# Kernel tuning notes

Measured on AMD Instinct MI355X. Metric: run time of the kernel, lower is better.

Reference implementation:

```python
import jax
import jax.numpy as jnp
from jax import lax

D_MODEL = 1024
BATCH = 8
SEQ = 4096
DEPTH = 2

GRID_W = 64
CTX_LEN = 256
NORM_EPS = 1e-6
N_MOD = 6

POOL_WINDOWS = (2, 4, 8, 16)
POOL_WIDTH = D_MODEL // 4
POOL_GROUP = POOL_WIDTH // len(POOL_WINDOWS)

MLA_HEADS = 8
MLA_NOPE = 64
MLA_ROPE = 32
MLA_V = 64
MLA_Q_RANK = 384
MLA_KV_RANK = 256
MLA_WIDTH = MLA_HEADS * MLA_V
Q_BLOCK = 128
ROPE_BASE = 10000.0

RWKV_HEAD = 64
RWKV_WIDTH = D_MODEL // 4
RWKV_HEADS = RWKV_WIDTH // RWKV_HEAD
DECAY_RANK = 64
AAA_RANK = 64
GATE_RANK = 128
RWKV_GN_EPS = 64e-5
RWKV_SIZES = (RWKV_WIDTH, RWKV_WIDTH, RWKV_WIDTH, DECAY_RANK, DECAY_RANK, AAA_RANK, AAA_RANK, GATE_RANK)
RWKV_IN = 3 * RWKV_WIDTH + 2 * DECAY_RANK + 2 * AAA_RANK + GATE_RANK

N_BRANCH = 3
IN_SIZES = (POOL_WIDTH, MLA_Q_RANK, MLA_KV_RANK, MLA_ROPE, RWKV_IN, N_BRANCH * D_MODEL)
IN_COLS = POOL_WIDTH + MLA_Q_RANK + MLA_KV_RANK + MLA_ROPE + RWKV_IN + N_BRANCH * D_MODEL
D_FF = 4 * D_MODEL


def split_cols(z, sizes):
    idx = []
    acc = 0
    for s in sizes[:-1]:
        acc += s
        idx.append(acc)
    return jnp.split(z, idx, axis=-1)


def rms_norm(x, g, eps=NORM_EPS):
    xf = x.astype(jnp.float32)
    y = xf * lax.rsqrt(jnp.mean(xf * xf, axis=-1, keepdims=True) + eps)
    return (y * g).astype(x.dtype)


def modulate(h, shift, scale):
    return h * (1.0 + scale) + shift


def axial_rope_tables(n_tokens):
    rows = n_tokens // GRID_W
    row = jnp.repeat(jnp.arange(rows), GRID_W).astype(jnp.float32)
    col = jnp.tile(jnp.arange(GRID_W), rows).astype(jnp.float32)
    n_freq = MLA_ROPE // 4
    inv_freq = jnp.power(ROPE_BASE, -jnp.arange(n_freq, dtype=jnp.float32) / n_freq)
    ang = jnp.concatenate([row[:, None] * inv_freq, col[:, None] * inv_freq], axis=-1)
    return jnp.cos(ang), jnp.sin(ang)


def apply_rope(x, cos, sin):
    half = MLA_ROPE // 2
    cos = cos.astype(x.dtype)
    sin = sin.astype(x.dtype)
    x1, x2 = x[..., :half], x[..., half:]
    return jnp.concatenate([x1 * cos - x2 * sin, x1 * sin + x2 * cos], axis=-1)


def pool_mixer(u, pool_w, pool_scale):
    B, L, _ = u.shape
    uf = u.astype(jnp.float32)
    csum = jnp.concatenate([jnp.zeros((B, 1, POOL_WIDTH), jnp.float32), jnp.cumsum(uf, axis=1)], axis=1)
    t = jnp.arange(L)
    groups = []
    for gi, win in enumerate(POOL_WINDOWS):
        sl = slice(gi * POOL_GROUP, (gi + 1) * POOL_GROUP)
        lo = jnp.clip(t - win // 2, 0, L)
        hi = jnp.clip(t + win // 2, 0, L)
        total = jnp.take(csum[..., sl], hi, axis=1) - jnp.take(csum[..., sl], lo, axis=1)
        mean = total / (hi - lo).astype(jnp.float32)[:, None]
        groups.append(mean - uf[..., sl])
    pooled = jnp.stack(groups, axis=2).astype(u.dtype)
    y = jnp.einsum('blgc,gcd->blgd', pooled, pool_w).reshape(B, L, POOL_WIDTH)
    return y * pool_scale


def mla_queries(q_c, p):
    B, L, _ = q_c.shape
    q = (rms_norm(q_c, p['mla_q_norm']) @ p['mla_w_uq']).reshape(B, L, MLA_HEADS, MLA_NOPE + MLA_ROPE)
    q_nope = rms_norm(q[..., :MLA_NOPE], p['qk_gain_q'][:MLA_NOPE])
    q_rope = rms_norm(q[..., MLA_NOPE:], p['qk_gain_q'][MLA_NOPE:])
    return q_nope, q_rope


def mla_keys(kv_c, k_r, p):
    B, L, _ = kv_c.shape
    kv = (rms_norm(kv_c, p['mla_kv_norm']) @ p['mla_w_ukv']).reshape(B, L, MLA_HEADS, MLA_NOPE + MLA_V)
    k_nope = rms_norm(kv[..., :MLA_NOPE], p['qk_gain_k'][:MLA_NOPE])
    v = kv[..., MLA_NOPE:]
    k_rope = rms_norm(k_r, p['qk_gain_k'][MLA_NOPE:])
    return k_nope, k_rope, v


def attend(qn, qr, kn, kr, v):
    s = jnp.einsum('bqhd,bkhd->bhqk', qn, kn) + jnp.einsum('bqhd,bkd->bhqk', qr, kr)
    s = s.astype(jnp.float32) * ((MLA_NOPE + MLA_ROPE) ** -0.5)
    prob = jax.nn.softmax(s, axis=-1)
    return jnp.einsum('bhqk,bkhd->bqhd', prob.astype(v.dtype), v)


def latent_attention(qn, qr, kn, kr, v):
    B, L, H, _ = qn.shape
    nb = L // Q_BLOCK

    def blocks(a):
        return jnp.moveaxis(a.reshape((B, nb, Q_BLOCK) + a.shape[2:]), 1, 0)

    out = lax.map(lambda q: attend(q[0], q[1], kn, kr, v), (blocks(qn), blocks(qr)))
    return jnp.moveaxis(out, 0, 1).reshape(B, L, H * MLA_V)


def bidir_shift(z, mu_prev, mu_next):
    zp = jnp.pad(z, ((0, 0), (1, 0), (0, 0)))[:, :-1]
    zn = jnp.pad(z, ((0, 0), (0, 1), (0, 0)))[:, 1:]
    return z + mu_prev * (zp - z) + mu_next * (zn - z)


def rwkv_prepare(z, p):
    B, L, _ = z.shape
    z = bidir_shift(z.astype(jnp.float32), p['rwkv_mu'][0], p['rwkv_mu'][1])
    r, k, v, wd_f, wd_b, ad_f, ad_b, gd = split_cols(z, RWKV_SIZES)

    def heads(t):
        return t.reshape(B, L, RWKV_HEADS, RWKV_HEAD).astype(jnp.float32)

    kk = heads(k * p['rwkv_kk'])
    kk = kk * lax.rsqrt(jnp.maximum(jnp.sum(kk * kk, axis=-1, keepdims=True), 1e-24))
    dirs = []
    for d, (wd, ad) in enumerate(((wd_f, ad_f), (wd_b, ad_b))):
        w_log = -jax.nn.softplus(-(p['rwkv_w0'][d] + jnp.tanh(wd) @ p['rwkv_w2'][d])) - 0.5
        decay = jnp.exp(-jnp.exp(w_log.astype(jnp.float32)))
        a = jax.nn.sigmoid(p['rwkv_a0'][d] + ad @ p['rwkv_a2'][d])
        k_d = k * (1.0 + (a - 1.0) * p['rwkv_ka'][d])
        a_h = heads(a)
        dirs.append((heads(decay), heads(k_d), -kk, kk * a_h))
    return heads(r), heads(v), gd, dirs


def rwkv7_scan(s0, r, decay, k, a_vec, b_vec, v, reverse, emit):
    def step(S, inp):
        r_t, w_t, k_t, a_t, b_t, v_t = inp
        sa = jnp.einsum('bhvk,bhk->bhv', S, a_t)
        S = S * w_t[:, :, None, :] + sa[..., None] * b_t[:, :, None, :] + v_t[..., None] * k_t[:, :, None, :]
        y = jnp.einsum('bhvk,bhk->bhv', S, r_t) if emit else None
        return S, y

    xs = tuple(jnp.moveaxis(t, 1, 0) for t in (r, decay, k, a_vec, b_vec, v))
    S, ys = lax.scan(step, s0, xs, reverse=reverse)
    return S, (jnp.moveaxis(ys, 0, 1) if emit else None)


def rwkv_readout(y, r, v, k_f, k_b, gd, p):
    B, L = y.shape[:2]
    mu = jnp.mean(y, axis=-1, keepdims=True)
    var = jnp.mean(jnp.square(y - mu), axis=-1, keepdims=True)
    yn = ((y - mu) * lax.rsqrt(var + RWKV_GN_EPS)).reshape(B, L, RWKV_WIDTH) * p['rwkv_ln_w'] + p['rwkv_ln_b']
    bonus = jnp.sum(r * (0.5 * (k_f + k_b)) * p['rwkv_rk'], axis=-1, keepdims=True) * v
    g = jax.nn.sigmoid(gd) @ p['rwkv_g2']
    return (yn + bonus.reshape(B, L, RWKV_WIDTH)) * g


def merge_branches(o_pool, o_mla, o_rwkv, gate_cols, p):
    g_pool, g_mla, g_rwkv = jnp.split(jax.nn.sigmoid(gate_cols), N_BRANCH, axis=-1)
    m = (g_pool * (o_pool @ p['w_br_pool'])
         + g_mla * (o_mla @ p['w_br_mla'])
         + g_rwkv * (o_rwkv @ p['w_br_rwkv']))
    return m @ p['w_o']


def mixer_sublayer(h_l, h_c, p, cos, sin, need_ctx):
    B, L, _ = h_l.shape
    Lc = h_c.shape[1]
    pool_l, qc_l, kvc_l, kr_l, rw_l, gate_l = split_cols(h_l @ p['w_in'], IN_SIZES)
    pool_c, qc_c, kvc_c, kr_c, rw_c, gate_c = split_cols(h_c @ p['w_in'], IN_SIZES)

    o_pool_l = pool_mixer(pool_l, p['pool_w'], p['pool_scale'])

    kn_c, krn_c, v_c = mla_keys(kvc_c, kr_c, p)
    kn_l, krn_l, v_l = mla_keys(kvc_l, kr_l, p)
    krn_l = apply_rope(krn_l, cos, sin)
    qn_l, qr_l = mla_queries(qc_l, p)
    qr_l = apply_rope(qr_l, cos[:, None, :], sin[:, None, :])
    o_mla_l = latent_attention(qn_l, qr_l,
                               jnp.concatenate([kn_l, kn_c], axis=1),
                               jnp.concatenate([krn_l, krn_c], axis=1),
                               jnp.concatenate([v_l, v_c], axis=1))

    r_c, vr_c, gd_c, dirs_c = rwkv_prepare(rw_c, p)
    r_l, vr_l, gd_l, dirs_l = rwkv_prepare(rw_l, p)
    s0 = jnp.zeros((B, RWKV_HEADS, RWKV_HEAD, RWKV_HEAD), jnp.float32)
    ys_l = []
    ys_c = []
    for d in range(2):
        rev = d == 1
        s_ctx, yc = rwkv7_scan(s0, r_c, *dirs_c[d], vr_c, rev, need_ctx)
        _, yl = rwkv7_scan(s_ctx, r_l, *dirs_l[d], vr_l, rev, True)
        ys_l.append(yl)
        ys_c.append(yc)
    o_rwkv_l = rwkv_readout(ys_l[0] + ys_l[1], r_l, vr_l, dirs_l[0][1], dirs_l[1][1], gd_l, p)

    out_l = merge_branches(o_pool_l, o_mla_l, o_rwkv_l, gate_l, p)
    if not need_ctx:
        return out_l, None

    o_pool_c = pool_mixer(pool_c, p['pool_w'], p['pool_scale'])
    qn_c, qr_c = mla_queries(qc_c, p)
    o_mla_c = attend(qn_c, qr_c, kn_c, krn_c, v_c).reshape(B, Lc, MLA_WIDTH)
    o_rwkv_c = rwkv_readout(ys_c[0] + ys_c[1], r_c, vr_c, dirs_c[0][1], dirs_c[1][1], gd_c, p)
    out_c = merge_branches(o_pool_c, o_mla_c, o_rwkv_c, gate_c, p)
    return out_l, out_c


def sq_relu_mlp(h, w1, w2):
    return jnp.square(jax.nn.relu(h @ w1)) @ w2


def setup_inputs(seed: int = 0) -> dict:
    key = jax.random.key(seed)
    keys = iter(jax.random.split(key, 48))

    def nrm(shape, scale):
        return scale * jax.random.normal(next(keys), shape, jnp.float32)

    D = D_MODEL
    return {
        'x': nrm((BATCH, SEQ, D), 1.0),
        'c': nrm((BATCH, D), 1.0),
# ... rest of the reference not shown
```

## Files before the change

### kernel.hip

```cpp
#include <hip/hip_runtime.h>
#include <hip/hip_cooperative_groups.h>
#include <stdint.h>
#include <cstdio>
namespace cg = cooperative_groups;

typedef unsigned short u16;
typedef __attribute__((ext_vector_type(8))) short bf16x8;
typedef __attribute__((ext_vector_type(4))) float f32x4;
typedef __attribute__((ext_vector_type(16))) float f32x16;
typedef __bf16 bf16x2_t __attribute__((ext_vector_type(2)));
typedef float float2_t __attribute__((ext_vector_type(2)));

#define DI __device__ __forceinline__

constexpr int D = 1024, NB = 8, L = 4096, LC = 256, LK = 4352;
constexpr int NTL = NB * L;
constexpr int NTC = NB * LC;
constexpr int NT = NTL + NTC;
constexpr int INC = 5152;
constexpr int ZA = 928;
constexpr int ZR = 1152;
constexpr int DFF = 4096;

constexpr size_t al256(size_t x) { return (x + 255) / 256 * 256; }
// ... 623 lines not shown
      z = bfhi(c0.x); zp = bfhi(cp.x); zn = bfhi(cn.x); out[1] = z + m0.y * (zp - z) + m1.y * (zn - z);
      z = bflo(c0.y); zp = bflo(cp.y); zn = bflo(cn.y); out[2] = z + m0.z * (zp - z) + m1.z * (zn - z);
      z = bfhi(c0.y); zp = bfhi(cp.y); zn = bfhi(cn.y); out[3] = z + m0.w * (zp - z) + m1.w * (zn - z);
    };
    auto product128 = [&](f32x4 (&ac)[4], const u16* W, int off) {
      bf16x8 aop[4][4];
#pragma unroll
      for (int ks = 0; ks < 4; ++ks)
#pragma unroll
        for (int ni = 0; ni < 4; ++ni) aop[ks][ni] = *(const bf16x8*)(W + (size_t)(wave * 64 + ni * 16 + lr) * 128 + ks * 32 + lq * 8);
#pragma unroll
      for (int ni = 0; ni < 4; ++ni) ac[ni] = f32x4{0.f, 0.f, 0.f, 0.f};
#pragma unroll
      for (int ks = 0; ks < 4; ++ks) {
        const bf16x8 bop = *(const bf16x8*)(TA + lr * TAL + off + ks * 32 + lq * 8);
#pragma unroll
        for (int ni = 0; ni < 4; ++ni) ac[ni] = __builtin_amdgcn_mfma_f32_16x16x32_bf16(aop[ks][ni], bop, ac[ni], 0, 0, 0);
      }
      __builtin_amdgcn_sched_barrier(0);
    };
    auto product64x2 = [&](f32x4 (&ac0)[4], f32x4 (&ac1)[4], const u16* W0, const u16* W1, int off0, int off1) {
      bf16x8 a0[2][4], a1[2][4];
#pragma unroll
      for (int ks = 0; ks < 2; ++ks)
#pragma unroll
        for (int ni = 0; ni < 4; ++ni) {
          a0[ks][ni] = *(const bf16x8*)(W0 + (size_t)(wave * 64 + ni * 16 + lr) * 64 + ks * 32 + lq * 8);
          a1[ks][ni] = *(const bf16x8*)(W1 + (size_t)(wave * 64 + ni * 16 + lr) * 64 + ks * 32 + lq * 8);
        }
#pragma unroll
      for (int ni = 0; ni < 4; ++ni) { ac0[ni] = f32x4{0.f, 0.f, 0.f, 0.f}; ac1[ni] = f32x4{0.f, 0.f, 0.f, 0.f}; }
#pragma unroll
      for (int ks = 0; ks < 2; ++ks) {
        const bf16x8 b0 = *(const bf16x8*)(TA + lr * TAL + off0 + ks * 32 + lq * 8);
        const bf16x8 b1 = *(const bf16x8*)(TA + lr * TAL + off1 + ks * 32 + lq * 8);
#pragma unroll
        for (int ni = 0; ni < 4; ++ni) {
          ac0[ni] = __builtin_amdgcn_mfma_f32_16x16x32_bf16(a0[ks][ni], b0, ac0[ni], 0, 0, 0);
          ac1[ni] = __builtin_amdgcn_mfma_f32_16x16x32_bf16(a1[ks][ni], b1, ac1[ni], 0, 0, 0);
        }
      }
      __builtin_amdgcn_sched_barrier(0);
    };
    float ss = 0.f;
#pragma unroll
    for (int ni = 0; ni < 4; ++ni) {
      const int ch = wave * 64 + ni * 16 + lq * 4;
      float kx[4]; shifted4(256 + ch, kx);
      const float4 kw = *(const float4*)(kkw + ch);
      const float a0 = kx[0] * kw.x, a1 = kx[1] * kw.y, a2 = kx[2] * kw.z, a3 = kx[3] * kw.w;
      ss += a0 * a0 + a1 * a1 + a2 * a2 + a3 * a3;
    }
    ss += __shfl_xor(ss, 16, 64); ss += __shfl_xor(ss, 32, 64);
    const float kinv = rsqrtf(fmaxf(ss, 1e-24f));
    {
      f32x4 ag[4];
      product128(ag, (const u16*)(wl + WO_RG2), 256);
#pragma unroll
      for (int ni = 0; ni < 4; ++ni) {
        const int ch = wave * 64 + ni * 16 + lq * 4;
        const size_t o = (size_t)row * 256 + ch;
        float rx[4], kx[4], vx[4];
        shifted4(ch, rx); shifted4(256 + ch, kx); shifted4(512 + ch, vx);
        const float4 kw = *(const float4*)(kkw + ch);
        *(uint2*)(sc + SA_R * (size_t)NT * 256 + o) = make_uint2(pack2(rx[0], rx[1]), pack2(rx[2], rx[3]));
        *(uint2*)(sc + SA_V * (size_t)NT * 256 + o) = make_uint2(pack2(vx[0], vx[1]), pack2(vx[2], vx[3]));
        *(uint2*)(sc + SA_KKN * (size_t)NT * 256 + o) = make_uint2(pack2(-kx[0] * kw.x * kinv, -kx[1] * kw.y * kinv), pack2(-kx[2] * kw.z * kinv, -kx[3] * kw.w * kinv));
        *(uint2*)(sc + SA_G * (size_t)NT * 256 + o) = make_uint2(pack2(ag[ni][0], ag[ni][1]), pack2(ag[ni][2], ag[ni][3]));
        __builtin_amdgcn_sched_barrier(0);
      }
    }
#pragma unroll 1
    for (int d = 0; d < 2; ++d) {
      f32x4 aw[4], aa[4];
      product64x2(aw, aa, (const u16*)(wl + WO_RW2) + (size_t)d * 256 * 64, (const u16*)(wl + WO_RA2) + (size_t)d * 256 * 64, d * 64, 128 + d * 64);
      u16* oOMW = sc + (d ? SA_OMWB : SA_OMWF) * (size_t)NT * 256;
      u16* oKD = sc + (d ? SA_KDB : SA_KDF) * (size_t)NT * 256;
      u16* oB = sc + (d ? SA_BB : SA_BF) * (size_t)NT * 256;
#pragma unroll
      for (int ni = 0; ni < 4; ++ni) {
        const int ch = wave * 64 + ni * 16 + lq * 4;
        const size_t o = (size_t)row * 256 + ch;
        float kx[4]; shifted4(256 + ch, kx);
        const float4 kw = *(const float4*)(kkw + ch);
        const float kkn[4] = {kx[0] * kw.x * kinv, kx[1] * kw.y * kinv, kx[2] * kw.z * kinv, kx[3] * kw.w * kinv};
        const float4 w0 = *(const float4*)(w0p + d * 256 + ch);
        const float4 a0 = *(const float4*)(a0p + d * 256 + ch);
        const float4 ka = *(const float4*)(kap + d * 256 + ch);
        const float w0a[4] = {w0.x, w0.y, w0.z, w0.w}, a0a[4] = {a0.x, a0.y, a0.z, a0.w}, kaa[4] = {ka.x, ka.y, ka.z, ka.w};
        float omw[4], kd[4], bb[4];
#pragma unroll
        for (int j = 0; j < 4; ++j) {
          const float xw = -(w0a[j] + aw[ni][j]);
          const float sp = fmaxf(xw, 0.f) + __logf(1.f + __expf(-fabsf(xw)));
          const float wlog = -sp - 0.5f;
          const float e = __expf(wlog);
          omw[j] = 1.f - __expf(-e);
          const float a = sigmoidf_(a0a[j] + aa[ni][j]);
          kd[j] = kx[j] * (1.f + (a - 1.f) * kaa[j]);
          bb[j] = kkn[j] * a;
        }
        *(uint2*)(oOMW + o) = make_uint2(pack2(omw[0], omw[1]), pack2(omw[2], omw[3]));
        *(uint2*)(oKD + o) = make_uint2(pack2(kd[0], kd[1]), pack2(kd[2], kd[3]));
        *(uint2*)(oB + o) = make_uint2(pack2(bb[0], bb[1]), pack2(bb[2], bb[3]));
        __builtin_amdgcn_sched_barrier(0);
      }
    }
  }
}

DI size_t qk_index(int m, int h) {
  const bool lat = m < NTL;
  const int b = lat ? m >> 12 : (m - NTL) >> 8;
  const int pos = lat ? m & 4095 : 4096 + ((m - NTL) & 255);
  return ((size_t)(b * 8 + h) * LK + pos) * 96;
}
DI void phase_qkv(const Params& p, int l, char* smem) {
  LAUNDER_IDS
  WAVE_COORDS
  const char* wl = p.ws + OFF_W + (size_t)l * W_LAYER;
  const u16* za = (const u16*)(p.ws + OFF_R2);
  const float* rsq0 = (const float*)(p.ws + OFF_RSQ); const float* rskv0 = (const float*)(p.ws + OFF_RSKV);
  u16* Qb = (u16*)(p.ws + OFF_R1); u16* Kb = (u16*)(p.ws + OFF_R1 + SZ_Q); u16* Vt = (u16*)(p.ws + OFF_R1 + 2 * SZ_Q);
  const float* rt0 = (const float*)(p.ws + OFF_ROPE);
  const float* gq0 = p.in[I_GQ] + l * 96; const float* gk0 = p.in[I_GK] + l * 96;
  const float QS = 0.10206207261596577f * 1.4426950408889634f;
  constexpr int NTM = NT / 256;
  for (int it = 0;; ++it) {
    int tm, tn;
    if (!tile_map(it, NTM, 6, blk__, gridDim.x, tm, tn)) break;
    f32x4 acc[8][4]; zero_accm<8, 4>(acc);
    {
      const int m0 = tm * 256, n0 = tn * 128;
      gemm256<8, 4>(acc, za + 256, ZA, (const u16*)(wl + WO_UQ), 384, 384, m0, n0, smem);
      EPI_BEGIN
      const float* gq = gq0; const float* rt = rt0; const float* rsq = rsq0;
      asm volatile("" : "+v"(gq), "+v"(rt), "+v"(rsq));
      const int nw = n0 + wc * 64;
#pragma unroll
      for (int mi = 0; mi < 8; ++mi) {
        __builtin_amdgcn_sched_barrier(0);
        const int m = m0 + wr * 128 + mi * 16 + lr;
        const float rs = rsq[m];
        if (nw < 512) {
          const int h = nw >> 6;
          float ss = 0.f;
#pragma unroll
          for (int ni = 0; ni < 4; ++ni)
#pragma unroll
            for (int j = 0; j < 4; ++j) { const float v = acc[mi][ni][j] * rs; ss += v * v; }
          ss += __shfl_xor(ss, 16, 64); ss += __shfl_xor(ss, 32, 64);
          const float f = rs * rsqrtf(ss * (1.f / 64.f) + 1e-6f) * QS;
          u16* dst = Qb + qk_index(m, h);
#pragma unroll
          for (int ni = 0; ni < 4; ++ni) {
            const int d = ni * 16 + lq * 4;
            const float4 g = *(const float4*)(gq + d);
            *(uint2*)(dst + d) = make_uint2(pack2(acc[mi][ni][0] * f * g.x, acc[mi][ni][1] * f * g.y), pack2(acc[mi][ni][2] * f * g.z, acc[mi][ni][3] * f * g.w));
          }
        } else {
          const bool lat = m < NTL;
          const int tt = m & 4095;
#pragma unroll
          for (int hh = 0; hh < 2; ++hh) {
            __builtin_amdgcn_sched_barrier(0);
            const int h = ((nw - 512) >> 5) + hh;
            float ss = 0.f;
#pragma unroll
            for (int ni = 0; ni < 2; ++ni)
#pragma unroll
              for (int j = 0; j < 4; ++j) { const float v = acc[mi][hh * 2 + ni][j] * rs; ss += v * v; }
            ss += __shfl_xor(ss, 16, 64); ss += __shfl_xor(ss, 32, 64);
            const float f = rs * rsqrtf(ss * (1.f / 32.f) + 1e-6f) * QS;
            const int i0 = lq * 4;
            const float4 g1 = *(const float4*)(gq + 64 + i0), g2 = *(const float4*)(gq + 80 + i0);
            const float g1a[4] = {g1.x, g1.y, g1.z, g1.w}, g2a[4] = {g2.x, g2.y, g2.z, g2.w};
            float o1[4], o2[4];
#pragma unroll
            for (int j = 0; j < 4; ++j) {
              const float x1 = acc[mi][hh * 2][j] * f * g1a[j], x2 = acc[mi][hh * 2 + 1][j] * f * g2a[j];
              float cs = 1.f, sn = 0.f;
              if (lat) {
                const int i = i0 + j;
                const int pp = i < 8 ? (tt >> 6) : (tt & 63);
                cs = rt[(pp * 8 + (i & 7)) * 2]; sn = rt[(pp * 8 + (i & 7)) * 2 + 1];
              }
              o1[j] = x1 * cs - x2 * sn; o2[j] = x1 * sn + x2 * cs;
            }
            u16* dst = Qb + qk_index(m, h) + 64;
            *(uint2*)(dst + i0) = make_uint2(pack2(o1[0], o1[1]), pack2(o1[2], o1[3]));
            *(uint2*)(dst + 16 + i0) = make_uint2(pack2(o2[0], o2[1]), pack2(o2[2], o2[3]));
          }
        }
      }
      EPI_END
    }
  }
  __builtin_amdgcn_sched_barrier(0);
  for (int it = 0;; ++it) {
    int tm, tn;
    if (!tile_map(it, NTM, 8, blk__, gridDim.x, tm, tn)) break;
    f32x4 acc[8][4]; zero_accm<8, 4>(acc);
    {
      const int h = tn, m0 = tm * 256, n0 = h * 128;
      gemm256<8, 4>(acc, za + 640, ZA, (const u16*)(wl + WO_UKV), 256, 256, m0, n0, smem);
      EPI_BEGIN
      const float* gk = gk0; const float* rskv = rskv0;
      asm volatile("" : "+v"(gk), "+v"(rskv));
#pragma unroll
      for (int mi = 0; mi < 8; ++mi) {
        __builtin_amdgcn_sched_barrier(0);
        const int m = m0 + wr * 128 + mi * 16 + lr;
        const float rs = rskv[m];
        if (wc == 0) {
          float ss = 0.f;
#pragma unroll
          for (int ni = 0; ni < 4; ++ni)
#pragma unroll
            for (int j = 0; j < 4; ++j) { const float v = acc[mi][ni][j] * rs; ss += v * v; }
          ss += __shfl_xor(ss, 16, 64); ss += __shfl_xor(ss, 32, 64);
          const float f = rs * rsqrtf(ss * (1.f / 64.f) + 1e-6f);
          u16* dst = Kb + qk_index(m, h);
#pragma unroll
          for (int ni = 0; ni < 4; ++ni) {
            const int d = ni * 16 + lq * 4;
            const float4 g = *(const float4*)(gk + d);
            *(uint2*)(dst + d) = make_uint2(pack2(acc[mi][ni][0] * f * g.x, acc[mi][ni][1] * f * g.y), pack2(acc[mi][ni][2] * f * g.z, acc[mi][ni][3] * f * g.w));
          }
          *(uint4*)(dst + 64 + lq * 8) = *(const uint4*)((const u16*)(p.ws + OFF_KR) + (size_t)m * 32 + lq * 8);
        } else {
          const bool lat = m < NTL;
          const int b = lat ? m >> 12 : (m - NTL) >> 8;
          const int pos = lat ? m & 4095 : 4096 + ((m - NTL) & 255);
          u16* dst = Vt + (size_t)(b * 8 + h) * 64 * LK + pos + (size_t)(lq * 4) * LK;
#pragma unroll
          for (int ni = 0; ni < 4; ++ni) {
            asm volatile("" : "+v"(dst));
#pragma unroll
            for (int j = 0; j < 4; ++j) dst[j * LK] = f2bf(acc[mi][ni][j] * rs);
            dst += 16 * LK;
          }
        }
      }
      EPI_END
    }
  }
}

DI int scan_row(int b, int dir, int s) {
  if (s < LC) return NTL + b * LC + (dir ? LC - 1 - s : s);
  const int t = s - LC;
  return b * L + (dir ? L - 1 - t : t);
}
DI void phase_scan(const Params& p, char* smem) {
  LAUNDER_IDS
  const int blk = blk__;
  if (blk >= 256) return;
  const int tid = tid__, lane = tid & 63, wave = tid >> 6, kq = lane & 15, rg = lane >> 4;
  const int chain = (blk & 7) + 8 * (blk >> 5), quarter = (blk >> 3) & 3;
  const int b = chain >> 3, h = (chain >> 1) & 3, dir = chain & 1;
  const u16* sc = (const u16*)(p.ws + OFF_R3);
  const size_t AS = (size_t)NT * 256;
  const u16* aOMW = sc + (dir ? SA_OMWB : SA_OMWF) * AS;
  const u16* aKD = sc + (dir ? SA_KDB : SA_KDF) * AS;
  const u16* aB = sc + (dir ? SA_BB : SA_BF) * AS;
  const u16* aKKN = sc + SA_KKN * AS;
  const u16* aR = sc + SA_R * AS;
  const u16* aV = sc + SA_V * AS;
  u16* Y = (u16*)(p.ws + OFF_R2) + (dir ? AS : 0);
  constexpr int CH = 16, BSZ = 5 * CH * 64 + CH * 16;
  float* buf = (float*)smem;
  const int st_ld = tid >> 4, k4 = (tid & 15) * 4;
  const int vrow = quarter * 16 + wave * 4 + rg;
  uint2 g0, g1, g2, g3, g4; u16 gv;
#define SCAN_GLOAD(CHUNK) do { \
    const int row_ = scan_row(b, dir, (CHUNK) * CH + st_ld); \
    const size_t o_ = (size_t)row_ * 256 + h * 64 + k4; \
    g0 = *(const uint2*)(aOMW + o_); g1 = *(const uint2*)(aKD + o_); g2 = *(const uint2*)(aB + o_); g3 = *(const uint2*)(aKKN + o_); g4 = *(const uint2*)(aR + o_); \
    gv = aV[(size_t)row_ * 256 + h * 64 + quarter * 16 + (tid & 15)]; } while (0)
#define SCAN_LSTORE(BI) do { \
    float* bb_ = buf + (BI) * BSZ + st_ld * 64 + k4; \
    *(float4*)(bb_ + 0 * CH * 64) = make_float4(1.f - bflo(g0.x), 1.f - bfhi(g0.x), 1.f - bflo(g0.y), 1.f - bfhi(g0.y)); \
    *(float4*)(bb_ + 1 * CH * 64) = make_float4(bflo(g1.x), bfhi(g1.x), bflo(g1.y), bfhi(g1.y)); \
    *(float4*)(bb_ + 2 * CH * 64) = make_float4(bflo(g2.x), bfhi(g2.x), bflo(g2.y), bfhi(g2.y)); \
    *(float4*)(bb_ + 3 * CH * 64) = make_float4(bflo(g3.x), bfhi(g3.x), bflo(g3.y), bfhi(g3.y)); \
    *(float4*)(bb_ + 4 * CH * 64) = make_float4(bflo(g4.x), bfhi(g4.x), bflo(g4.y), bfhi(g4.y)); \
    buf[(BI) * BSZ + 5 * CH * 64 + st_ld * 16 + (tid & 15)] = bf2f(gv); } while (0)
  float2_t S01 = {0.f, 0.f}, S23 = {0.f, 0.f};
  __builtin_amdgcn_s_setprio(3);
  __syncthreads();
  SCAN_GLOAD(0); SCAN_LSTORE(0);
  __syncthreads();
  constexpr int NCH = LK / CH;
  for (int c = 0; c < NCH; ++c) {
    if (c + 1 < NCH) SCAN_GLOAD(c + 1);
    const float* bb = buf + (c & 1) * BSZ;
    const int rowbase = scan_row(b, dir, c * CH);
    const int rstep = dir ? -1 : 1;
    const float* bl = bb + kq * 4;
    const float* bv = bb + 5 * CH * 64 + wave * 4 + rg;
    float4 fw = *(const float4*)(bl + 0 * CH * 64), fk = *(const float4*)(bl + 1 * CH * 64), fb = *(const float4*)(bl + 2 * CH * 64),
           fa = *(const float4*)(bl + 3 * CH * 64), fr = *(const float4*)(bl + 4 * CH * 64);
    float vv = bv[0];
    float ysel = 0.f;
#pragma unroll
    for (int s = 0; s < CH; ++s) {
      const float2_t a01 = {fa.x, fa.y}, a23 = {fa.z, fa.w};
      const float2_t w01 = {fw.x, fw.y}, w23 = {fw.z, fw.w}, k01 = {fk.x, fk.y}, k23 = {fk.z, fk.w}, b01 = {fb.x, fb.y}, b23 = {fb.z, fb.w};
      const float2_t r01 = {fr.x, fr.y}, r23 = {fr.z, fr.w};
      const float2_t vv2 = {vv, vv};
      if (s + 1 < CH) {
        fw = *(const float4*)(bl + 0 * CH * 64 + (s + 1) * 64); fk = *(const float4*)(bl + 1 * CH * 64 + (s + 1) * 64); fb = *(const float4*)(bl + 2 * CH * 64 + (s + 1) * 64);
        fa = *(const float4*)(bl + 3 * CH * 64 + (s + 1) * 64); fr = *(const float4*)(bl + 4 * CH * 64 + (s + 1) * 64);
        vv = bv[(s + 1) * 16];
      }
      float2_t t2 = S01 * a01; t2 = S23 * a23 + t2;
      const float sa = rowsum16(t2.x + t2.y);
      const float2_t sa2 = {sa, sa};
      float2_t u01 = vv2 * k01; u01 = sa2 * b01 + u01; S01 = S01 * w01 + u01;
      float2_t u23 = vv2 * k23; u23 = sa2 * b23 + u23; S23 = S23 * w23 + u23;
      float2_t y2 = S01 * r01; y2 = S23 * r23 + y2;
      const float y = rowsum16(y2.x + y2.y);
      ysel = (kq == s) ? y : ysel;
    }
    Y[(size_t)(rowbase + rstep * kq) * 256 + h * 64 + vrow] = f2bf(ysel);
    if (c + 1 < NCH) SCAN_LSTORE((c + 1) & 1);
    __syncthreads();
  }
  __builtin_amdgcn_s_setprio(0);
#undef SCAN_GLOAD
#undef SCAN_LSTORE
}

constexpr int KSL = 104, VSL = 68;
template <int B0>
DI bf16x8 pack8(const f32x16& v) {
  uint4 pw;
  pw.x = pack2(v[B0 + 0], v[B0 + 1]); pw.y = pack2(v[B0 + 2], v[B0 + 3]); pw.z = pack2(v[B0 + 4], v[B0 + 5]); pw.w = pack2(v[B0 + 6], v[B0 + 7]);
  return __builtin_bit_cast(bf16x8, pw);
}
DI void pv_step(f32x16& o0, f32x16& o1, const u16* Vc, int r32, int kb, bf16x8 pf) {
  {
    const uint2 lo = *(const uint2*)(Vc + r32 * VSL + kb), hi2 = *(const uint2*)(Vc + r32 * VSL + kb + 8);
    const bf16x8 va = __builtin_bit_cast(bf16x8, make_uint4(lo.x, lo.y, hi2.x, hi2.y));
    o0 = __builtin_amdgcn_mfma_f32_32x32x16_bf16(va, pf, o0, 0, 0, 0);
  }
  {
    const uint2 lo = *(const uint2*)(Vc + (32 + r32) * VSL + kb), hi2 = *(const uint2*)(Vc + (32 + r32) * VSL + kb + 8);
    const bf16x8 va = __builtin_bit_cast(bf16x8, make_uint4(lo.x, lo.y, hi2.x, hi2.y));
    o1 = __builtin_amdgcn_mfma_f32_32x32x16_bf16(va, pf, o1, 0, 0, 0);
  }
}
DI void attn_item(const Params& p, int item, char* smem) {
  LAUNDER_IDS
  const int tid = tid__, lane = tid & 63, wave = tid >> 6, r32 = lane & 31, hi = lane >> 5;
  int bh, qpos0, key0, nkt, orow0;
  if (item < 2048) { bh = item >> 5; const int qb = item & 31; qpos0 = qb * 128; key0 = 0; nkt = LK / 64; orow0 = (bh >> 3) * L + qpos0; }
  else { const int it = item - 2048; bh = it >> 1; const int qb = it & 1; qpos0 = 4096 + qb * 128; key0 = 4096; nkt = LC / 64; orow0 = NTL + (bh >> 3) * LC + qb * 128; }
  const int h = bh & 7;
  const u16* Qp = (const u16*)(p.ws + OFF_R1) + ((size_t)bh * LK + qpos0 + wave * 32 + r32) * 96 + hi * 8;
  const u16* Kp = (const u16*)(p.ws + OFF_R1 + SZ_Q) + ((size_t)bh * LK + key0) * 96;
  const u16* Vp = (const u16*)(p.ws + OFF_R1 + 2 * SZ_Q) + (size_t)bh * 64 * LK + key0;
  u16* Ks = (u16*)smem;
  u16* Vs = Ks + 2 * 64 * KSL;
  bf16x8 qr[6];
#pragma unroll
  for (int d0 = 0; d0 < 6; ++d0) qr[d0] = *(const bf16x8*)(Qp + d0 * 16);
  uint4 sk0, sk1, sk2, sv0, sv1;
  const int kr0 = tid / 12, kc0 = tid - kr0 * 12, kr1 = (tid + 256) / 12, kc1 = (tid + 256) - kr1 * 12, kr2 = (tid + 512) / 12, kc2 = (tid + 512) - kr2 * 12;
  const int vd0 = tid >> 3, vc0 = tid & 7, vd1 = vd0 + 32;
#define gload(kt) do { \
    sk0 = *(const uint4*)(Kp + (size_t)((kt) * 64 + kr0) * 96 + kc0 * 8); sk1 = *(const uint4*)(Kp + (size_t)((kt) * 64 + kr1) * 96 + kc1 * 8); \
    sk2 = *(const uint4*)(Kp + (size_t)((kt) * 64 + kr2) * 96 + kc2 * 8); \
    sv0 = *(const uint4*)(Vp + (size_t)vd0 * LK + (kt) * 64 + vc0 * 8); sv1 = *(const uint4*)(Vp + (size_t)vd1 * LK + (kt) * 64 + vc0 * 8); } while (0)
#define lstore(bi) do { \
    *(uint4*)(Ks + (bi) * 64 * KSL + kr0 * KSL + kc0 * 8) = sk0; *(uint4*)(Ks + (bi) * 64 * KSL + kr1 * KSL + kc1 * 8) = sk1; *(uint4*)(Ks + (bi) * 64 * KSL + kr2 * KSL + kc2 * 8) = sk2; \
    { u16* dst = Vs + (bi) * 64 * VSL + vd0 * VSL + vc0 * 8; *(uint2*)dst = make_uint2(sv0.x, sv0.y); *(uint2*)(dst + 4) = make_uint2(sv0.z, sv0.w); } \
    { u16* dst = Vs + (bi) * 64 * VSL + vd1 * VSL + vc0 * 8; *(uint2*)dst = make_uint2(sv1.x, sv1.y); *(uint2*)(dst + 4) = make_uint2(sv1.z, sv1.w); } } while (0)
  f32x16 o0, o1;
#pragma unroll
  for (int i = 0; i < 16; ++i) { o0[i] = 0.f; o1[i] = 0.f; }
  float mrun = -1e30f, lrun = 0.f;
  __syncthreads();
  gload(0); lstore(0);
  __syncthreads();
  for (int kt = 0; kt < nkt; ++kt) {
    const int cur = kt & 1;
    if (kt + 1 < nkt) gload(kt + 1);
    const u16* Kc = Ks + cur * 64 * KSL;
    const u16* Vc = Vs + cur * 64 * VSL;
    f32x16 p0, p1;
#pragma unroll
    for (int i = 0; i < 16; ++i) { p0[i] = 0.f; p1[i] = 0.f; }
#pragma unroll
    for (int d0 = 0; d0 < 6; ++d0) {
      const bf16x8 a0 = *(const bf16x8*)(Kc + r32 * KSL + d0 * 16 + hi * 8);
      const bf16x8 a1 = *(const bf16x8*)(Kc + (32 + r32) * KSL + d0 * 16 + hi * 8);
      p0 = __builtin_amdgcn_mfma_f32_32x32x16_bf16(a0, qr[d0], p0, 0, 0, 0);
      p1 = __builtin_amdgcn_mfma_f32_32x32x16_bf16(a1, qr[d0], p1, 0, 0, 0);
    }
    float mx = p0[0];
#pragma unroll
    for (int i = 1; i < 16; ++i) mx = fmaxf(mx, p0[i]);
#pragma unroll
    for (int i = 0; i < 16; ++i) mx = fmaxf(mx, p1[i]);
    mx = fmaxf(mx, __shfl_xor(mx, 32, 64));
    if (!__all(mx - mrun <= 8.f)) {
      const float mn = fmaxf(mrun, mx);
      const float alpha = __builtin_amdgcn_exp2f(mrun - mn);
      mrun = mn; lrun *= alpha;
#pragma unroll
      for (int i = 0; i < 16; ++i) { o0[i] *= alpha; o1[i] *= alpha; }
    }
    float ps = 0.f;
#pragma unroll
    for (int i = 0; i < 16; ++i) { p0[i] = __builtin_amdgcn_exp2f(p0[i] - mrun); ps += p0[i]; }
#pragma unroll
    for (int i = 0; i < 16; ++i) { p1[i] = __builtin_amdgcn_exp2f(p1[i] - mrun); ps += p1[i]; }
    lrun += ps;
    pv_step(o0, o1, Vc, r32, 0 + hi * 4, pack8<0>(p0));
    pv_step(o0, o1, Vc, r32, 16 + hi * 4, pack8<8>(p0));
    pv_step(o0, o1, Vc, r32, 32 + hi * 4, pack8<0>(p1));
    pv_step(o0, o1, Vc, r32, 48 + hi * 4, pack8<8>(p1));
    if (kt + 1 < nkt) lstore(cur ^ 1);
    __syncthreads();
  }
  lrun += __shfl_xor(lrun, 32, 64);
  const float inv = 1.f / lrun;
  u16* om = (u16*)(p.ws + OFF_OMLA) + (size_t)(orow0 + wave * 32 + r32) * 512 + h * 64;
#pragma unroll
  for (int g = 0; g < 4; ++g) {
    const int d = 8 * g + 4 * hi;
    *(uint2*)(om + d) = make_uint2(pack2(o0[4 * g] * inv, o0[4 * g + 1] * inv), pack2(o0[4 * g + 2] * inv, o0[4 * g + 3] * inv));
    *(uint2*)(om + 32 + d) = make_uint2(pack2(o1[4 * g] * inv, o1[4 * g + 1] * inv), pack2(o1[4 * g + 2] * inv, o1[4 * g + 3] * inv));
  }
#undef gload
#undef lstore
}

DI void readout_row(const Params& p, int l, int r) {
  LAUNDER_IDS
  const int lane = tid__ & 63;
  const u16* sc = (const u16*)(p.ws + OFF_R3);
  const size_t AS = (size_t)NT * 256;
  const size_t o = (size_t)r * 256 + lane * 4;
  const u16* Yf = (const u16*)(p.ws + OFF_R2);
  const uint2 yf = *(const uint2*)(Yf + o), yb = *(const uint2*)(Yf + AS + o);
  const uint2 ur = *(const uint2*)(sc + SA_R * AS + o), uv = *(const uint2*)(sc + SA_V * AS + o);
  const uint2 kf = *(const uint2*)(sc + SA_KDF * AS + o), kb = *(const uint2*)(sc + SA_KDB * AS + o), ug = *(const uint2*)(sc + SA_G * AS + o);
  float y[4] = {bflo(yf.x) + bflo(yb.x), bfhi(yf.x) + bfhi(yb.x), bflo(yf.y) + bflo(yb.y), bfhi(yf.y) + bfhi(yb.y)};
  const float rr[4] = {bflo(ur.x), bfhi(ur.x), bflo(ur.y), bfhi(ur.y)};
  const float vv[4] = {bflo(uv.x), bfhi(uv.x), bflo(uv.y), bfhi(uv.y)};
  const float km[4] = {0.5f * (bflo(kf.x) + bflo(kb.x)), 0.5f * (bfhi(kf.x) + bfhi(kb.x)), 0.5f * (bflo(kf.y) + bflo(kb.y)), 0.5f * (bfhi(kf.y) + bfhi(kb.y))};
  const float gg[4] = {bflo(ug.x), bfhi(ug.x), bflo(ug.y), bfhi(ug.y)};
  const float4 rk4 = *(const float4*)(p.in[I_RK] + l * 256 + lane * 4);
  const float4 lw4 = *(const float4*)(p.in[I_LNW] + l * 256 + lane * 4);
  const float4 lb4 = *(const float4*)(p.in[I_LNB] + l * 256 + lane * 4);
  const float rk[4] = {rk4.x, rk4.y, rk4.z, rk4.w}, lw[4] = {lw4.x, lw4.y, lw4.z, lw4.w}, lb[4] = {lb4.x, lb4.y, lb4.z, lb4.w};
  float s = y[0] + y[1] + y[2] + y[3];
  s = rowsum16(s);
  const float mu = s * (1.f / 64.f);
  float q = 0.f, bn = 0.f;
#pragma unroll
  for (int j = 0; j < 4; ++j) { const float d = y[j] - mu; q += d * d; bn += rr[j] * km[j] * rk[j]; }
  q = rowsum16(q); bn = rowsum16(bn);
  const float rstd = rsqrtf(q * (1.f / 64.f) + 64e-5f);
  float ov[4];
#pragma unroll
  for (int j = 0; j < 4; ++j) ov[j] = ((y[j] - mu) * rstd * lw[j] + lb[j] + bn * vv[j]) * gg[j];
  u16* orw = (u16*)(p.ws + OFF_R3 + SA_KKN * SZ_TOK256 + (size_t)NT * 512 * 2);
  *(uint2*)(orw + o) = make_uint2(pack2(ov[0], ov[1]), pack2(ov[2], ov[3]));
}

DI void phase_attn(const Params& p, int l, char* smem) {
  LAUNDER_IDS
  __shared__ int qslot_sh;
  const int nattn = (l == 0) ? 2048 + 128 : 2048;
  unsigned* ctr = (unsigned*)(p.ws + OFF_BAR) + 16 + l * 16;
  for (;;) {
    __syncthreads();
    if (tid__ == 0) qslot_sh = (int)__hip_atomic_fetch_add(ctr, 1u, __ATOMIC_RELAXED, __HIP_MEMORY_SCOPE_AGENT);
    __syncthreads();
    const int it = qslot_sh;
    if (it >= nattn) break;
    attn_item(p, it, smem);
  }
}
DI void phase_readout(const Params& p, int l, int Mout) {
  LAUNDER_IDS
  const int wave = tid__ >> 6;
  for (int r = blk__ * 4 + wave; r < Mout; r += gridDim.x * 4) readout_row(p, l, r);
}

DI void phase_merge(const Params& p, int l, int Mout, char* smem) {
  LAUNDER_IDS
  WAVE_COORDS
  const char* wl = p.ws + OFF_W + (size_t)l * W_LAYER;
  const u16* hg = (const u16*)(p.ws + OFF_HBG);
  const u16* opool = (const u16*)(p.ws + OFF_R4);
  const u16* omla = (const u16*)(p.ws + OFF_OMLA);
  const u16* orw = (const u16*)(p.ws + OFF_R3 + SA_KKN * SZ_TOK256) + (size_t)NT * 512;
  u16* mo = (u16*)(p.ws + OFF_R1);
  const int ntm = Mout / 128;
  for (int it = 0;; ++it) {
    int tm, tn;
    if (!tile_map(it, ntm, 8, blk__, gridDim.x, tm, tn)) break;
    const int m0 = tm * 128, n0 = tn * 128;
    f32x4 msum[4][4]; zero_accm<4, 4>(msum);
#pragma unroll 1
    for (int br = 0; br < 3; ++br) {
      unsigned gpk[4][4][2];
      {
        f32x4 ag[4][4]; zero_accm<4, 4>(ag);
        gemm256<4, 4>(ag, hg, 1024, (const u16*)(wl + WO_WIN) + (size_t)(2080 + br * 1024) * 1024, 1024, 1024, m0, n0, smem);
#pragma unroll
        for (int mi = 0; mi < 4; ++mi)
#pragma unroll
          for (int ni = 0; ni < 4; ++ni) {
            gpk[mi][ni][0] = pack2(sigmoidf_(ag[mi][ni][0]), sigmoidf_(ag[mi][ni][1]));
            gpk[mi][ni][1] = pack2(sigmoidf_(ag[mi][ni][2]), sigmoidf_(ag[mi][ni][3]));
          }
      }
      __builtin_amdgcn_sched_barrier(0);
      f32x4 ab[4][4]; zero_accm<4, 4>(ab);
      {
        const int Kb = br == 1 ? 512 : 256;
        const u16* Ab = br == 0 ? opool : br == 1 ? omla : orw;
        const u16* Wb = (const u16*)(wl + (br == 0 ? WO_BRP : br == 1 ? WO_BRM : WO_BRR));
        gemm256<4, 4>(ab, Ab, Kb, Wb, Kb, Kb, m0, n0, smem);
      }
#pragma unroll
      for (int mi = 0; mi < 4; ++mi)
#pragma unroll
        for (int ni = 0; ni < 4; ++ni) {
          msum[mi][ni][0] += bflo(gpk[mi][ni][0]) * ab[mi][ni][0];
          msum[mi][ni][1] += bfhi(gpk[mi][ni][0]) * ab[mi][ni][1];
          msum[mi][ni][2] += bflo(gpk[mi][ni][1]) * ab[mi][ni][2];
          msum[mi][ni][3] += bfhi(gpk[mi][ni][1]) * ab[mi][ni][3];
        }
      __builtin_amdgcn_sched_barrier(0);
    }
    EPI_BEGIN
#pragma unroll
    for (int mi = 0; mi < 4; ++mi) {
      const int m = m0 + wr * 64 + mi * 16 + lr;
#pragma unroll
      for (int ni = 0; ni < 4; ++ni) {
        const int n = n0 + wc * 64 + ni * 16 + lq * 4;
        *(uint2*)(mo + (size_t)m * 1024 + n) = make_uint2(pack2(msum[mi][ni][0], msum[mi][ni][1]), pack2(msum[mi][ni][2], msum[mi][ni][3]));
      }
    }
    EPI_END
  }
}

DI void phase_resid(const Params& p, const u16* A, int K, const u16* Bt, const float* gate  ,
                    const float* xl_in, const float* xc_in, float* xl_out, float* xc_out, int Mout, char* smem) {
  LAUNDER_IDS
  WAVE_COORDS
  const int ntm = Mout / 256;
  for (int it = 0;; ++it) {
    int tm, tn;
    if (!tile_map(it, ntm, 8, blk__, gridDim.x, tm, tn)) break;
    const int m0 = tm * 256, n0 = tn * 128;
    f32x4 acc[8][4]; zero_accm<8, 4>(acc);
    gemm256<8, 4>(acc, A, K, Bt, K, K, m0, n0, smem);
    EPI_BEGIN
#pragma unroll
    for (int mi = 0; mi < 8; ++mi) {
      const int m = m0 + wr * 128 + mi * 16 + lr;
      const int b9 = m < NTL ? m >> 12 : 8;
      const float* xi = xrow(xl_in, xc_in, m);
      float* xo = m < NTL ? xl_out + (size_t)m * D : xc_out + (size_t)(m - NTL) * D;
#pragma unroll
      for (int ni = 0; ni < 4; ++ni) {
        const int n = n0 + wc * 64 + ni * 16 + lq * 4;
        const float4 g = *(const float4*)(gate + (size_t)b9 * 6144 + n);
        const float4 xv = *(const float4*)(xi + n);
        float4 ov;
        ov.x = xv.x + g.x * acc[mi][ni][0]; ov.y = xv.y + g.y * acc[mi][ni][1]; ov.z = xv.z + g.z * acc[mi][ni][2]; ov.w = xv.w + g.w * acc[mi][ni][3];
        *(float4*)(xo + n) = ov;
      }
      __builtin_amdgcn_sched_barrier(0);
    }
    EPI_END
  }
}
DI void phase_mlp1(const Params& p, int l, int Mout, char* smem) {
  LAUNDER_IDS
  WAVE_COORDS
  const char* wl = p.ws + OFF_W + (size_t)l * W_LAYER;
  const u16* hb = (const u16*)(p.ws + OFF_HB2);
  u16* U = (u16*)(p.ws + OFF_R1);
  const int ntm = Mout / 256;
  for (int it = 0;; ++it) {
    int tm, tn;
    if (!tile_map(it, ntm, 32, blk__, gridDim.x, tm, tn)) break;
    const int m0 = tm * 256, n0 = tn * 128;
    f32x4 acc[8][4]; zero_accm<8, 4>(acc);
    gemm256<8, 4>(acc, hb, 1024, (const u16*)(wl + WO_W1), 1024, 1024, m0, n0, smem);
    EPI_BEGIN
#pragma unroll
    for (int mi = 0; mi < 8; ++mi) {
      const int m = m0 + wr * 128 + mi * 16 + lr;
#pragma unroll
      for (int ni = 0; ni < 4; ++ni) {
        const int n = n0 + wc * 64 + ni * 16 + lq * 4;
        float v[4];
#pragma unroll
        for (int j = 0; j < 4; ++j) { const float a = fmaxf(acc[mi][ni][j], 0.f); v[j] = a * a; }
        *(uint2*)(U + (size_t)m * DFF + n) = make_uint2(pack2(v[0], v[1]), pack2(v[2], v[3]));
      }
      __builtin_amdgcn_sched_barrier(0);
    }
    EPI_END
  }
}

__global__ void __launch_bounds__(256, 2) fwd_megakernel(Params pk) {
  __shared__ __attribute__((aligned(16))) char smem[73728];
  cg::grid_group grid = cg::this_grid();
  if (threadIdx.x == 0) { g_base_sh[0] = (unsigned long long)pk.ws; g_base_sh[1] = (unsigned long long)pk.out; }
  xcd_barrier_post((unsigned*)(pk.ws + OFF_BAR));
  __syncthreads();
  phase_prep(pk, smem);
  if (pk.ws == nullptr) grid.sync();
  xcd_barrier();
  phase_tables(pk);
  xcd_barrier();
#define CTXBUF ((float*)(p.ws + OFF_CTX))
#define XLP (l == 0 ? p.in[I_X] : (const float*)p.out)
#define XCP (l == 0 ? p.in[I_CTX] : (const float*)CTXBUF)
#define MOUT (l == 0 ? NT : NTL)
#define WLP (p.ws + OFF_W + (size_t)l * W_LAYER)
#define TABP(nrm) ((const float*)(p.ws + OFF_TAB) + (size_t)(l * 2 + (nrm)) * 9 * 2048)
#define MODP(j) ((const float*)(p.ws + OFF_MODS) + (size_t)l * 9 * 6144 + (j) * 1024)
#ifndef PROBE_Q
#define PROBE_Q -1
#endif
#pragma nounroll
  for (int ph = 0; ph < 22; ++ph) {
    const int l = ph >= 11 ? 1 : 0, q = ph - l * 11;
    Params p = pk;
    {
      asm volatile("" ::: "memory");
      unsigned long long w_ = g_base_sh[0], o_ = g_base_sh[1];
      unsigned wl_ = (unsigned)w_, wh_ = (unsigned)(w_ >> 32), ol_ = (unsigned)o_, oh_ = (unsigned)(o_ >> 32);
      wl_ = __builtin_amdgcn_readfirstlane(wl_); wh_ = __builtin_amdgcn_readfirstlane(wh_); ol_ = __builtin_amdgcn_readfirstlane(ol_); oh_ = __builtin_amdgcn_readfirstlane(oh_);
      asm volatile("" : "+s"(wl_), "+s"(wh_), "+s"(ol_), "+s"(oh_));
      p.ws = (char*)(((unsigned long long)wh_ << 32) | wl_); p.out = (float*)(((unsigned long long)oh_ << 32) | ol_);
    }
#pragma nounroll
    for (int rep = 0; rep < (q == PROBE_Q ? 2 : 1); ++rep)
    switch (q) {
      case 0: phase_norm(XLP, XCP, TABP(0), (u16*)(p.ws + OFF_HB1), NT); break;
      case 1: phase_zgemm(p, l, smem); break;
      case 2: phase_tokA(p, l); phase_tokB(p, l, smem); break;
      case 3: phase_qkv(p, l, smem); break;
      case 4: phase_scan(p, smem); phase_attn(p, l, smem); break;
      case 5: phase_norm(XLP, XCP, TABP(0), (u16*)(p.ws + OFF_HBG), MOUT); phase_readout(p, l, MOUT); break;
      case 6: phase_merge(p, l, MOUT, smem); break;
      case 7: phase_resid(p, (const u16*)(p.ws + OFF_R1), 1024, (const u16*)(WLP + WO_WO), MODP(2), XLP, XCP, p.out, CTXBUF, MOUT, smem); break;
      case 8: phase_norm(p.out, CTXBUF, TABP(1), (u16*)(p.ws + OFF_HB2), MOUT); break;
      case 9: phase_mlp1(p, l, MOUT, smem); break;
      default: phase_resid(p, (const u16*)(p.ws + OFF_R1), 4096, (const u16*)(WLP + WO_W2), MODP(5), p.out, CTXBUF, p.out, CTXBUF, MOUT, smem); break;
    }
    if (ph != 21) xcd_barrier();
  }
}

extern "C" void kernel_launch(void* const* d_in, const int* in_sizes, int n_in, void* d_out, int out_size, void* d_ws, size_t ws_size, hipStream_t stream) {
  static int grid_blocks = 0;
  if (!grid_blocks) {
    int dev = 0, cus = 0, per_cu = 0;
    hipGetDevice(&dev);
    hipDeviceGetAttribute(&cus, hipDeviceAttributeMultiprocessorCount, dev);
    hipOccupancyMaxActiveBlocksPerMultiprocessor(&per_cu, fwd_megakernel, 256, 0);
    if (per_cu > 2) per_cu = 2;
    if (per_cu < 1) per_cu = 1;
    grid_blocks = cus * per_cu;
    if (ws_size < WS_END) fprintf(stderr, "kernel_launch: workspace too small: %zu < %zu\n", ws_size, (size_t)WS_END);
  }
  Params p{};
  for (int i = 0; i < 34; ++i) p.in[i] = (const float*)d_in[i];
  p.out = (float*)d_out;
  p.ws = (char*)d_ws;
  hipMemsetAsync(d_ws, 0, 16384, stream);
  void* args[] = {&p};
  hipError_t e = hipLaunchCooperativeKernel((void*)fwd_megakernel, dim3(grid_blocks), dim3(256), args, 0, stream);
  if (e != hipSuccess) fprintf(stderr, "cooperative launch failed: %s (grid %d)\n", hipGetErrorString(e), grid_blocks);
}
```

Before: 6.628 ms.

## Deepen attention K/V prefetch to two tiles and overlap scan reductions

In the attention loop, global loads are now issued two tiles ahead using two register sets, so each tile's load has a full extra tile of compute to hide its latency. The loop is unrolled by two over a lambda, and the cross-half max now uses permlane32_swap. In the RWKV scan, the output row-sum for step s is deferred and interleaved with the state reduction of step s+1 through hand-written DPP adds, which shortens the serial dependency chain. The cost is higher register pressure from the doubled prefetch registers. The unrolled attention loop also assumes an even tile count, which holds here (68 and 4 tiles).

```diff
diff --git a/kernel.hip b/kernel.hip
--- a/kernel.hip
+++ b/kernel.hip
@@ -949,7 +949,7 @@
     float4 fw = *(const float4*)(bl + 0 * CH * 64), fk = *(const float4*)(bl + 1 * CH * 64), fb = *(const float4*)(bl + 2 * CH * 64),
            fa = *(const float4*)(bl + 3 * CH * 64), fr = *(const float4*)(bl + 4 * CH * 64);
     float vv = bv[0];
-    float ysel = 0.f;
+    float ysel = 0.f, ypart = 0.f;
 #pragma unroll
     for (int s = 0; s < CH; ++s) {
       const float2_t a01 = {fa.x, fa.y}, a23 = {fa.z, fa.w};
@@ -962,14 +962,23 @@
         vv = bv[(s + 1) * 16];
       }
       float2_t t2 = S01 * a01; t2 = S23 * a23 + t2;
-      const float sa = rowsum16(t2.x + t2.y);
-      const float2_t sa2 = {sa, sa};
-      float2_t u01 = vv2 * k01; u01 = sa2 * b01 + u01; S01 = S01 * w01 + u01;
-      float2_t u23 = vv2 * k23; u23 = sa2 * b23 + u23; S23 = S23 * w23 + u23;
+      const float2_t q01 = S01 * w01 + vv2 * k01, q23 = S23 * w23 + vv2 * k23;
+      float xs = t2.x + t2.y, ys = ypart;
+      xs += __builtin_bit_cast(float, __builtin_amdgcn_update_dpp(0, __builtin_bit_cast(int, xs), 0x128, 0xf, 0xf, false));
+      ys += __builtin_bit_cast(float, __builtin_amdgcn_update_dpp(0, __builtin_bit_cast(int, ys), 0x128, 0xf, 0xf, false));
+      xs += __builtin_bit_cast(float, __builtin_amdgcn_update_dpp(0, __builtin_bit_cast(int, xs), 0x124, 0xf, 0xf, false));
+      ys += __builtin_bit_cast(float, __builtin_amdgcn_update_dpp(0, __builtin_bit_cast(int, ys), 0x124, 0xf, 0xf, false));
+      xs += __builtin_bit_cast(float, __builtin_amdgcn_update_dpp(0, __builtin_bit_cast(int, xs), 0x122, 0xf, 0xf, false));
+      ys += __builtin_bit_cast(float, __builtin_amdgcn_update_dpp(0, __builtin_bit_cast(int, ys), 0x122, 0xf, 0xf, false));
+      xs += __builtin_bit_cast(float, __builtin_amdgcn_update_dpp(0, __builtin_bit_cast(int, xs), 0x121, 0xf, 0xf, false));
+      ys += __builtin_bit_cast(float, __builtin_amdgcn_update_dpp(0, __builtin_bit_cast(int, ys), 0x121, 0xf, 0xf, false));
+      if (s > 0) ysel = (kq == s - 1) ? ys : ysel;
+      const float2_t sa2 = {xs, xs};
+      S01 = sa2 * b01 + q01; S23 = sa2 * b23 + q23;
       float2_t y2 = S01 * r01; y2 = S23 * r23 + y2;
-      const float y = rowsum16(y2.x + y2.y);
-      ysel = (kq == s) ? y : ysel;
-    }
+      ypart = y2.x + y2.y;
+    }
+    { const float yl = rowsum16(ypart); ysel = (kq == CH - 1) ? yl : ysel; }
     Y[(size_t)(rowbase + rstep * kq) * 256 + h * 64 + vrow] = f2bf(ysel);
     if (c + 1 < NCH) SCAN_LSTORE((c + 1) & 1);
     __syncthreads();
@@ -1013,27 +1022,22 @@
   bf16x8 qr[6];
 #pragma unroll
   for (int d0 = 0; d0 < 6; ++d0) qr[d0] = *(const bf16x8*)(Qp + d0 * 16);
-  uint4 sk0, sk1, sk2, sv0, sv1;
+  uint4 ak0, ak1, ak2, av0, av1, bk0, bk1, bk2, bv0, bv1;
   const int kr0 = tid / 12, kc0 = tid - kr0 * 12, kr1 = (tid + 256) / 12, kc1 = (tid + 256) - kr1 * 12, kr2 = (tid + 512) / 12, kc2 = (tid + 512) - kr2 * 12;
   const int vd0 = tid >> 3, vc0 = tid & 7, vd1 = vd0 + 32;
-#define gload(kt) do { \
-    sk0 = *(const uint4*)(Kp + (size_t)((kt) * 64 + kr0) * 96 + kc0 * 8); sk1 = *(const uint4*)(Kp + (size_t)((kt) * 64 + kr1) * 96 + kc1 * 8); \
-    sk2 = *(const uint4*)(Kp + (size_t)((kt) * 64 + kr2) * 96 + kc2 * 8); \
-    sv0 = *(const uint4*)(Vp + (size_t)vd0 * LK + (kt) * 64 + vc0 * 8); sv1 = *(const uint4*)(Vp + (size_t)vd1 * LK + (kt) * 64 + vc0 * 8); } while (0)
-#define lstore(bi) do { \
-    *(uint4*)(Ks + (bi) * 64 * KSL + kr0 * KSL + kc0 * 8) = sk0; *(uint4*)(Ks + (bi) * 64 * KSL + kr1 * KSL + kc1 * 8) = sk1; *(uint4*)(Ks + (bi) * 64 * KSL + kr2 * KSL + kc2 * 8) = sk2; \
-    { u16* dst = Vs + (bi) * 64 * VSL + vd0 * VSL + vc0 * 8; *(uint2*)dst = make_uint2(sv0.x, sv0.y); *(uint2*)(dst + 4) = make_uint2(sv0.z, sv0.w); } \
-    { u16* dst = Vs + (bi) * 64 * VSL + vd1 * VSL + vc0 * 8; *(uint2*)dst = make_uint2(sv1.x, sv1.y); *(uint2*)(dst + 4) = make_uint2(sv1.z, sv1.w); } } while (0)
+#define gload(S, kt) do { \
+    S##k0 = *(const uint4*)(Kp + (size_t)((kt) * 64 + kr0) * 96 + kc0 * 8); S##k1 = *(const uint4*)(Kp + (size_t)((kt) * 64 + kr1) * 96 + kc1 * 8); \
+    S##k2 = *(const uint4*)(Kp + (size_t)((kt) * 64 + kr2) * 96 + kc2 * 8); \
+    S##v0 = *(const uint4*)(Vp + (size_t)vd0 * LK + (kt) * 64 + vc0 * 8); S##v1 = *(const uint4*)(Vp + (size_t)vd1 * LK + (kt) * 64 + vc0 * 8); } while (0)
+#define lstore(S, bi) do { \
+    *(uint4*)(Ks + (bi) * 64 * KSL + kr0 * KSL + kc0 * 8) = S##k0; *(uint4*)(Ks + (bi) * 64 * KSL + kr1 * KSL + kc1 * 8) = S##k1; *(uint4*)(Ks + (bi) * 64 * KSL + kr2 * KSL + kc2 * 8) = S##k2; \
+    { u16* dst = Vs + (bi) * 64 * VSL + vd0 * VSL + vc0 * 8; *(uint2*)dst = make_uint2(S##v0.x, S##v0.y); *(uint2*)(dst + 4) = make_uint2(S##v0.z, S##v0.w); } \
+    { u16* dst = Vs + (bi) * 64 * VSL + vd1 * VSL + vc0 * 8; *(uint2*)dst = make_uint2(S##v1.x, S##v1.y); *(uint2*)(dst + 4) = make_uint2(S##v1.z, S##v1.w); } } while (0)
   f32x16 o0, o1;
 #pragma unroll
   for (int i = 0; i < 16; ++i) { o0[i] = 0.f; o1[i] = 0.f; }
   float mrun = -1e30f, lrun = 0.f;
-  __syncthreads();
-  gload(0); lstore(0);
-  __syncthreads();
-  for (int kt = 0; kt < nkt; ++kt) {
-    const int cur = kt & 1;
-    if (kt + 1 < nkt) gload(kt + 1);
+  auto tile_compute = [&](int cur) {
     const u16* Kc = Ks + cur * 64 * KSL;
     const u16* Vc = Vs + cur * 64 * VSL;
     f32x16 p0, p1;
@@ -1051,7 +1055,8 @@
     for (int i = 1; i < 16; ++i) mx = fmaxf(mx, p0[i]);
 #pragma unroll
     for (int i = 0; i < 16; ++i) mx = fmaxf(mx, p1[i]);
-    mx = fmaxf(mx, __shfl_xor(mx, 32, 64));
+    { auto rr = __builtin_amdgcn_permlane32_swap(__float_as_uint(mx), __float_as_uint(mx), false, false);
+      mx = fmaxf(__uint_as_float(rr[0]), __uint_as_float(rr[1])); }
     if (!__all(mx - mrun <= 8.f)) {
       const float mn = fmaxf(mrun, mx);
       const float alpha = __builtin_amdgcn_exp2f(mrun - mn);
@@ -1069,7 +1074,19 @@
     pv_step(o0, o1, Vc, r32, 16 + hi * 4, pack8<8>(p0));
     pv_step(o0, o1, Vc, r32, 32 + hi * 4, pack8<0>(p1));
     pv_step(o0, o1, Vc, r32, 48 + hi * 4, pack8<8>(p1));
-    if (kt + 1 < nkt) lstore(cur ^ 1);
+  };
+  __syncthreads();
+  gload(a, 0); lstore(a, 0);
+  gload(a, 1);
+  __syncthreads();
+  for (int kt = 0; kt < nkt; kt += 2) {
+    if (kt + 2 < nkt) gload(b, kt + 2);
+    tile_compute(0);
+    lstore(a, 1);
+    __syncthreads();
+    if (kt + 3 < nkt) gload(a, kt + 3);
+    tile_compute(1);
+    if (kt + 2 < nkt) lstore(b, 0);
     __syncthreads();
   }
   lrun += __shfl_xor(lrun, 32, 64);
```

Measured after the change: 6.559 ms. About the same (-1.0%).
